# Kernel optimization log

Hardware: AMD Instinct MI355X
Metric: run time of the kernel (lower is better)

## Reference

```python
import math
import jax, jax.numpy as jnp
from jax import lax

D_MODEL = 1024
BATCH = 1
SEQ = 16384
DEPTH = 1
DEC_BATCH = 8
DEC_SEQ = 8192

MIX_WIDTH = D_MODEL
ATTN_WIDTH = D_MODEL // 2
ATTN_HEAD_DIM = 64
ATTN_HEADS = ATTN_WIDTH // ATTN_HEAD_DIM
ATTN_KV_HEADS = 2
ATTN_GROUP = ATTN_HEADS // ATTN_KV_HEADS
KV_DIM = ATTN_KV_HEADS * ATTN_HEAD_DIM
WINDOW = 128
BLOCK = 128
DN_WIDTH = MIX_WIDTH - ATTN_WIDTH
DN_HEAD_DIM = 128
DN_HEADS = DN_WIDTH // DN_HEAD_DIM
CONV_WIDTH = 5
CONV_PAD = CONV_WIDTH // 2
CHUNK = 64
D_FF = 2816
ALPHA = (2.0 * DEPTH) ** 0.25
BETA_INIT = (8.0 * DEPTH) ** -0.25
LN_EPS = 1e-5
RMS_EPS = 1e-6

OFF_AK = ATTN_WIDTH
OFF_AV = OFF_AK + KV_DIM
OFF_DQ = OFF_AV + KV_DIM
OFF_DK = OFF_DQ + DN_WIDTH
OFF_DV = OFF_DK + DN_WIDTH
OFF_Z = OFF_DV + DN_WIDTH
OFF_B = OFF_Z + DN_WIDTH
OFF_A = OFF_B + 2 * DN_HEADS
PROJ_DIM = OFF_A + 2 * DN_HEADS
SPLIT_POINTS = (OFF_AK, OFF_AV, OFF_DQ, OFF_DK, OFF_DV, OFF_Z, OFF_B, OFF_A)


def layer_norm(x, gain, bias):
    xf = x.astype(jnp.float32)
    mu = jnp.mean(xf, axis=-1, keepdims=True)
    var = jnp.mean(jnp.square(xf - mu), axis=-1, keepdims=True)
    y = (xf - mu) * lax.rsqrt(var + LN_EPS) * gain.astype(jnp.float32) + bias.astype(jnp.float32)
    return y.astype(x.dtype)


def swiglu(x, w_in, w_out):
    gate, up = jnp.split(x @ w_in, 2, axis=-1)
    return (jax.nn.silu(gate) * up) @ w_out


def l2norm(t):
    return t * lax.rsqrt(jnp.sum(t * t, axis=-1, keepdims=True) + RMS_EPS)


def windowed_gqa_attention(q, k, v, sink):
    b, l, _ = q.shape
    nb = l // BLOCK
    qb = q.reshape(b, nb, BLOCK, ATTN_KV_HEADS, ATTN_GROUP, ATTN_HEAD_DIM)

    def band(t):
        tp = jnp.pad(t, ((0, 0), (BLOCK, BLOCK), (0, 0)))
        tp = tp.reshape(b, nb + 2, BLOCK, ATTN_KV_HEADS, ATTN_HEAD_DIM)
        return jnp.concatenate([tp[:, :-2], tp[:, 1:-1], tp[:, 2:]], axis=2)

    kb, vb = band(k), band(v)
    scores = jnp.einsum('bnqhgd,bnkhd->bnhgqk', qb, kb,
                        preferred_element_type=jnp.float32) * (ATTN_HEAD_DIM ** -0.5)
    qi = jnp.arange(BLOCK)[:, None]
    kj = jnp.arange(3 * BLOCK)[None, :]
    dist = jnp.abs(qi - kj + BLOCK)
    in_win = dist <= WINDOW
    s_abs = (jnp.arange(nb)[:, None] - 1) * BLOCK + jnp.arange(3 * BLOCK)[None, :]
    in_seq = (s_abs >= 0) & (s_abs < l)
    mask = in_win[None, :, :] & in_seq[:, None, :]
    slopes = 2.0 ** (-8.0 * jnp.arange(1, ATTN_HEADS + 1, dtype=jnp.float32) / ATTN_HEADS)
    alibi = (-slopes[:, None, None] * dist.astype(jnp.float32)[None]).reshape(
        ATTN_KV_HEADS, ATTN_GROUP, BLOCK, 3 * BLOCK)
    logits = jnp.where(mask[None, :, None, None], scores + alibi[None, None], -jnp.inf)
    sink_l = sink.astype(jnp.float32).reshape(ATTN_KV_HEADS, ATTN_GROUP)[None, None, :, :, None, None]
    m = jnp.maximum(jnp.max(logits, axis=-1, keepdims=True), sink_l)
    p = jnp.exp(logits - m)
    probs = p / (jnp.sum(p, axis=-1, keepdims=True) + jnp.exp(sink_l - m))
    out = jnp.einsum('bnhgqk,bnkhd->bnqhgd', probs.astype(vb.dtype), vb)
    return out.reshape(b, l, ATTN_WIDTH)


def short_conv(x, w):
    c = x.shape[-1]
    return lax.conv_general_dilated(x, w[:, None, :], window_strides=(1,),
                                    padding=[(CONV_PAD, CONV_PAD)],
                                    dimension_numbers=('NWC', 'WIO', 'NWC'),
                                    feature_group_count=c)


def gated_delta_chunked(q, k, v, g, beta):
    b, h, l, dk = q.shape
    dv = v.shape[-1]
    nc = l // CHUNK
    q = q.reshape(b, h, nc, CHUNK, dk)
    k = k.reshape(b, h, nc, CHUNK, dk)
    v = v.reshape(b, h, nc, CHUNK, dv)
    gc = jnp.cumsum(g.reshape(b, h, nc, CHUNK), axis=-1)
    beta = beta.reshape(b, h, nc, CHUNK)
    idx = jnp.arange(CHUNK)
    incl = idx[:, None] >= idx[None, :]
    strict = idx[:, None] > idx[None, :]
    diff = gc[..., :, None] - gc[..., None, :]
    decay = jnp.where(incl, jnp.exp(jnp.where(incl, diff, 0.0)), 0.0)
    k_beta = k * beta[..., None]
    m = jnp.where(strict, jnp.einsum('bhnid,bhnjd->bhnij', k_beta, k) * decay, 0.0)
    a = m + jnp.eye(CHUNK, dtype=m.dtype)
    rhs = jnp.concatenate([v * beta[..., None], k_beta * jnp.exp(gc)[..., None]], axis=-1)
    sol = lax.linalg.triangular_solve(a, rhs, left_side=True, lower=True, unit_diagonal=True)
    u, w = sol[..., :dv], sol[..., dv:]
    attn = jnp.where(incl, jnp.einsum('bhnid,bhnjd->bhnij', q, k) * decay, 0.0)
    q_dec = q * jnp.exp(gc)[..., None]
    k_dec = k * jnp.exp(gc[..., -1:] - gc)[..., None]
    g_last = jnp.exp(gc[..., -1])

    def step(state, xs):
        q_c, k_c, u_c, w_c, attn_c, gl_c = xs
        v_new = u_c - jnp.einsum('bhcd,bhde->bhce', w_c, state)
        o_c = (jnp.einsum('bhcd,bhde->bhce', q_c, state)
               + jnp.einsum('bhij,bhje->bhie', attn_c, v_new))
        state = state * gl_c[..., None, None] + jnp.einsum('bhcd,bhce->bhde', k_c, v_new)
        return state, o_c

    xs = tuple(jnp.moveaxis(t, 2, 0) for t in (q_dec, k_dec, u, w, attn, g_last))
    s0 = jnp.zeros((b, h, dk, dv), jnp.float32)
    _, o = lax.scan(step, s0, xs)
    return jnp.moveaxis(o, 0, 2).reshape(b, h, l, dv)


def hybrid_mixer(x, w_in, conv_w, sink, a_log, dt_bias, norm_gain, w_out):
    b, l, _ = x.shape
    proj = x @ w_in
    aq, ak, av, dq, dk_, dv_, z, bb, aa = jnp.split(proj, SPLIT_POINTS, axis=-1)
    o_attn = windowed_gqa_attention(aq, ak, av, sink)
    qkv = jax.nn.silu(short_conv(jnp.concatenate([dq, dk_, dv_], axis=-1), conv_w))
    dq, dk_, dv_ = jnp.split(qkv, 3, axis=-1)

    def heads(t):
        return t.reshape(b, l, DN_HEADS, DN_HEAD_DIM).transpose(0, 2, 1, 3).astype(jnp.float32)

    q = l2norm(heads(dq)) * (DN_HEAD_DIM ** -0.5)
    k = l2norm(heads(dk_))
    v = heads(dv_)
    beta = jax.nn.sigmoid(bb.astype(jnp.float32)).reshape(b, l, 2, DN_HEADS).transpose(2, 0, 3, 1)
    a_in = aa.astype(jnp.float32).reshape(b, l, 2, DN_HEADS).transpose(2, 0, 3, 1)
    g = -jnp.exp(a_log.astype(jnp.float32))[:, None, :, None] * jax.nn.softplus(
        a_in + dt_bias.astype(jnp.float32)[:, None, :, None])
    o_fwd = gated_delta_chunked(q, k, v, g[0], beta[0])
    o_bwd = jnp.flip(gated_delta_chunked(jnp.flip(q, 2), jnp.flip(k, 2), jnp.flip(v, 2),
                                         jnp.flip(g[1], 2), jnp.flip(beta[1], 2)), 2)
    o = (o_fwd + o_bwd).transpose(0, 2, 1, 3)
    zg = z.astype(jnp.float32).reshape(b, l, DN_HEADS, DN_HEAD_DIM)
    o = (o * lax.rsqrt(jnp.mean(o * o, axis=-1, keepdims=True) + RMS_EPS)
         * norm_gain.astype(jnp.float32) * jax.nn.silu(zg))
    o_dn = o.reshape(b, l, DN_WIDTH).astype(x.dtype)
    return jnp.concatenate([o_attn, o_dn], axis=-1) @ w_out


def setup_inputs(seed: int = 0) -> dict:
    key = jax.random.key(seed)
    ks = jax.random.split(key, 16)
    f32 = jnp.float32
    x_prompt = jax.random.normal(ks[0], (BATCH, SEQ, D_MODEL), f32)
    x_sample = jax.random.normal(ks[1], (DEC_BATCH, DEC_SEQ, D_MODEL), f32)
    ffn1_w_in = jax.random.normal(ks[2], (DEPTH, D_MODEL, 2 * D_FF), f32) * (D_MODEL ** -0.5) * BETA_INIT
    ffn1_w_out = jax.random.normal(ks[3], (DEPTH, D_FF, D_MODEL), f32) * (D_FF ** -0.5) * BETA_INIT
    col_scale = jnp.concatenate([
        jnp.ones((OFF_AV,), f32), jnp.full((KV_DIM,), BETA_INIT, f32),
        jnp.ones((OFF_DV - OFF_DQ,), f32), jnp.full((DN_WIDTH,), BETA_INIT, f32),
        jnp.ones((PROJ_DIM - OFF_Z,), f32)])
    w_in = jax.random.normal(ks[4], (DEPTH, D_MODEL, PROJ_DIM), f32) * (D_MODEL ** -0.5) * col_scale
    conv_w = jax.random.normal(ks[5], (DEPTH, CONV_WIDTH, 3 * DN_WIDTH), f32) * (CONV_WIDTH ** -0.5)
    attn_sink = jax.random.normal(ks[6], (DEPTH, ATTN_HEADS), f32) * 0.5
    dn_a_log = jnp.log(jax.random.uniform(ks[7], (DEPTH, 2, DN_HEADS), f32, 1.0, 16.0))
    dt = jnp.exp(jax.random.uniform(ks[8], (DEPTH, 2, DN_HEADS), f32, math.log(1e-3), math.log(1e-1)))
    dn_dt_bias = dt + jnp.log(-jnp.expm1(-dt))
    dn_norm_gain = 1.0 + 0.02 * jax.random.normal(ks[9], (DEPTH, DN_HEAD_DIM), f32)
    w_out = jax.random.normal(ks[10], (DEPTH, MIX_WIDTH, D_MODEL), f32) * (MIX_WIDTH ** -0.5) * BETA_INIT
    ffn2_w_in = jax.random.normal(ks[11], (DEPTH, D_MODEL, 2 * D_FF), f32) * (D_MODEL ** -0.5) * BETA_INIT
    ffn2_w_out = jax.random.normal(ks[12], (DEPTH, D_FF, D_MODEL), f32) * (D_FF ** -0.5) * BETA_INIT
    ln_gain = 1.0 + 0.02 * jax.random.normal(ks[13], (DEPTH, 3, D_MODEL), f32)
    ln_bias = 0.02 * jax.random.normal(ks[14], (DEPTH, 3, D_MODEL), f32)
    return {"x_prompt": x_prompt, "x_sample": x_sample,
            "ffn1_w_in": ffn1_w_in, "ffn1_w_out": ffn1_w_out,
            "w_in": w_in, "conv_w": conv_w, "attn_sink": attn_sink,
            "dn_a_log": dn_a_log, "dn_dt_bias": dn_dt_bias, "dn_norm_gain": dn_norm_gain,
            "w_out": w_out, "ffn2_w_in": ffn2_w_in, "ffn2_w_out": ffn2_w_out,
            "ln_gain": ln_gain, "ln_bias": ln_bias}


def reference(x_prompt, x_sample, ffn1_w_in, ffn1_w_out, w_in, conv_w, attn_sink,
              dn_a_log, dn_dt_bias, dn_norm_gain, w_out, ffn2_w_in, ffn2_w_out,
              ln_gain, ln_bias):
    def trunk(x):
        for i in range(DEPTH):
            x = layer_norm(ALPHA * x + 0.5 * swiglu(x, ffn1_w_in[i], ffn1_w_out[i]),
                           ln_gain[i, 0], ln_bias[i, 0])
            x = layer_norm(ALPHA * x + hybrid_mixer(x, w_in[i], conv_w[i], attn_sink[i],
                                                   dn_a_log[i], dn_dt_bias[i],
                                                   dn_norm_gain[i], w_out[i]),
                           ln_gain[i, 1], ln_bias[i, 1])
            x = layer_norm(ALPHA * x + 0.5 * swiglu(x, ffn2_w_in[i], ffn2_w_out[i]),
                           ln_gain[i, 2], ln_bias[i, 2])
        return x

    y_prompt = trunk(x_prompt)
    y_sample = trunk(x_sample)
    return (y_prompt, y_sample)
```

## Files before the change

### kernel.hip

```cpp
#include <hip/hip_runtime.h>
#include <hip/hip_cooperative_groups.h>
#include <cstdio>
#include <cstdint>
#include <cmath>
namespace cg = cooperative_groups;
namespace pg8 {
#define PG8_LAS __attribute__((address_space(3)))
typedef unsigned short bf16_t;
typedef short bf16x8 __attribute__((ext_vector_type(8)));
typedef float f32x4 __attribute__((ext_vector_type(4)));
typedef unsigned u32x4 __attribute__((ext_vector_type(4)));
constexpr int BM = 256, BK = 64, HALF = 128, HTB = HALF * BK * 2  , STAGE_BYTES = 8 * HTB, NXCD = 8, WGM = 8;

__host__ __device__ __forceinline__ int lds_byte(int r, int c) { const int st = (r >> 4) * 2 + (c >> 5), rr = r & 15, cc = c & 31, ob = rr * 64 + cc * 2; return st * 1024 + (ob ^ (((ob >> 9) & 1) << 5)); }
__host__ __device__ __forceinline__ void stage_rc(int b, int& R, int& C) { const int st = b / 1024, sb = b % 1024, swz = sb ^ (((sb >> 9) & 1) << 5); R = (st >> 1) * 16 + swz / 64; C = (st & 1) * 32 + (swz % 64) / 2; }
__host__ __device__ __forceinline__ int perm32(int rho) { const int n = rho >> 4, i = rho & 15; return 8 * (i >> 2) + 4 * n + (i & 3); }

struct Unit { int pm, pn; };
struct Gemm { const bf16_t* A; const bf16_t* Bt; int M, N, K; };

struct StaticOrder {
    int nM, nN, nwg, G, c;
    __host__ __device__ void init(int M, int N, int G_, int c_) { nM = M / BM; nN = N / BM; nwg = nM * nN; G = G_; c = c_; }
    __host__ __device__ bool next(int i, Unit& u) const {
// ... 249 lines not shown
#pragma unroll
    for (int j = 0; j < 4; ++j) { const int n = (lane >> 3) + 8 * j; const LAS float* s = scr + (8 * c) * 33 + n;
        u32x4 o; o.x = cvtpk(s[0 * 33], s[1 * 33]); o.y = cvtpk(s[2 * 33], s[3 * 33]); o.z = cvtpk(s[4 * 33], s[5 * 33]); o.w = cvtpk(s[6 * 33], s[7 * 33]);
        *(u32x4*)(WT + (size_t)(r0 + n) * K + k0 + 8 * c) = o; }
    asm volatile("s_waitcnt lgkmcnt(0)" ::: "memory");
}
__device__ __forceinline__ void phase_p0(const Params& P, LAS unsigned char* lds, int gw, int NGW, int wave, int lane) {
    LAS float* scr = (LAS float*)(lds + wave * 16384);
    unsigned char* ws = P.ws;
    constexpr int I_1IN = (DM / 64) * (2 * DFF / 32), I_1OUT = (DFF / 64) * (DM / 32), I_IN = (DM / 64) * (NPROJ / 32), I_OUT = (DM / 64) * (DM / 32);
    constexpr int NITEMS = 2 * I_1IN + 2 * I_1OUT + I_IN + I_OUT;
    for (int it = gw; it < NITEMS; it += NGW) {
        int r = it;
        if (r < I_1IN) { p0_transpose_item(P.in[2], DM, 2 * DFF, 2 * DFF, (bf16*)(ws + WS_W1IN), 1, scr, r, lane); continue; } r -= I_1IN;
        if (r < I_1IN) { p0_transpose_item(P.in[11], DM, 2 * DFF, 2 * DFF, (bf16*)(ws + WS_W2IN), 1, scr, r, lane); continue; } r -= I_1IN;
        if (r < I_1OUT) { p0_transpose_item(P.in[3], DFF, DM, DM, (bf16*)(ws + WS_W1OUT), 0, scr, r, lane); continue; } r -= I_1OUT;
        if (r < I_1OUT) { p0_transpose_item(P.in[12], DFF, DM, DM, (bf16*)(ws + WS_W2OUT), 0, scr, r, lane); continue; } r -= I_1OUT;
        if (r < I_IN) { p0_transpose_item(P.in[4], DM, PROJ, NPROJ, (bf16*)(ws + WS_WIN), 0, scr, r, lane); continue; } r -= I_IN;
        p0_transpose_item(P.in[10], DM, DM, DM, (bf16*)(ws + WS_WOUT), 0, scr, r, lane);
    }
    bf16* XB = (bf16*)(ws + WS_XB);
    for (int m = gw; m < TT; m += NGW) {
        const float* xr = (m < SEQ0) ? P.in[0] + (size_t)m * DM : P.in[1] + (size_t)(m - SEQ0) * DM;
#pragma unroll
        for (int j = 0; j < 4; ++j) { const f32x4 v = *((const f32x4*)xr + lane + 64 * j); u32x2 o; o.x = cvtpk(v.x, v.y); o.y = cvtpk(v.z, v.w); *((u32x2*)(XB + (size_t)m * DM) + lane + 64 * j) = o; }
    }
}

__device__ __forceinline__ void phase_ln(float* io, bf16* XB, const float* gain, const float* bias, bool wr_bf, int gw, int NGW, int lane) {
    f32x4 gv[4], bv[4];
#pragma unroll
    for (int j = 0; j < 4; ++j) { gv[j] = *((const f32x4*)gain + lane + 64 * j); bv[j] = *((const f32x4*)bias + lane + 64 * j); }
    for (int m = gw; m < TT; m += NGW) {
        f32x4* xr = (f32x4*)(io + (size_t)m * DM) + lane;
        f32x4 v[4]; float s = 0.f;
#pragma unroll
        for (int j = 0; j < 4; ++j) { v[j] = xr[64 * j]; s += (v[j].x + v[j].y) + (v[j].z + v[j].w); }
        const float mean = wave_sum(s) * (1.f / DM); float s2 = 0.f;
#pragma unroll
        for (int j = 0; j < 4; ++j) { v[j] = v[j] - mean; s2 += (v[j].x * v[j].x + v[j].y * v[j].y) + (v[j].z * v[j].z + v[j].w * v[j].w); }
        const float rstd = 1.f / sqrtf(wave_sum(s2) * (1.f / DM) + LN_EPS);
#pragma unroll
        for (int j = 0; j < 4; ++j) { const f32x4 y = v[j] * rstd * gv[j] + bv[j]; xr[64 * j] = y;
            if (wr_bf) { u32x2 o; o.x = cvtpk(y.x, y.y); o.y = cvtpk(y.z, y.w); *((u32x2*)(XB + (size_t)m * DM) + lane + 64 * j) = o; } }
    }
}

constexpr int AT_KSTR = 144;
constexpr int AT_VSTR = 784;
constexpr int AT_K = 0, AT_V = 384 * AT_KSTR;
__device__ __forceinline__ void phase_attn(const bf16* AQKV, bf16* XB, const float* sink, LAS unsigned char* lds, int tid, int wave, int lane) {
    const int ql = lane & 31, hi = lane >> 5;
    for (int unit = blockIdx.x; unit < (TT / 128) * 2; unit += gridDim.x) {
        const int blk = unit >> 1, kvh = unit & 1, r0 = blk * 128;
        int s0, L; seq_of(r0, s0, L);
        __syncthreads();
        for (int c = tid; c < 384 * 8; c += NT) {
            const int kk = c >> 3, ch = c & 7, arow = r0 - 128 + kk;
            const bool valid = arow >= s0 && arow < s0 + L;
            u32x4 kv = {0u, 0u, 0u, 0u}, vv = {0u, 0u, 0u, 0u};
            if (valid) { const bf16* rp = AQKV + (size_t)arow * 768 + 64 * kvh + 8 * ch; kv = *(const u32x4*)(rp + 512); vv = *(const u32x4*)(rp + 640); }
            lds_st<u32x4>(lds, AT_K + kk * AT_KSTR + ch * 16, kv);
#pragma unroll
            for (int e = 0; e < 8; ++e) { const unsigned w = vv[e >> 1]; lds_st<unsigned short>(lds, AT_V + (8 * ch + e) * AT_VSTR + kk * 2, (unsigned short)((e & 1) ? (w >> 16) : (w & 0xffffu))); }
        }
        __syncthreads();
#pragma unroll 1
        for (int gi = 0; gi < 2; ++gi) {
            const int gq = wave * 2 + gi, hl = gq >> 2, qq = gq & 3, hq = 4 * kvh + hl;
            const int qrow = r0 + 32 * qq + ql;
            bf16x8 qf[4];
#pragma unroll
            for (int ks = 0; ks < 4; ++ks) qf[ks] = *(const bf16x8*)(AQKV + (size_t)qrow * 768 + 64 * hq + 16 * ks + 8 * hi);
            const float slope2 = exp2f(-(float)(hq + 1)) * LOG2E;
            float m = sink[hq] * LOG2E, l = 1.0f;
            f32x16 o0, o1;
#pragma unroll
            for (int r = 0; r < 16; ++r) { o0[r] = 0.f; o1[r] = 0.f; }
#pragma unroll 1
            for (int jt = qq; jt <= qq + 8; ++jt) {
                f32x16 s;
#pragma unroll
                for (int r = 0; r < 16; ++r) s[r] = 0.f;
#pragma unroll
                for (int ks = 0; ks < 4; ++ks) { const bf16x8 kf = lds_ld<bf16x8>(lds, AT_K + (32 * jt + ql) * AT_KSTR + (16 * ks + 8 * hi) * 2); s = MFMA32(kf, qf[ks], s); }
                float mx = m;
#pragma unroll
                for (int r = 0; r < 16; ++r) {
                    const int kk = 32 * jt + crow(r, hi); const int dist = 128 + 32 * qq + ql - kk; const int ad = dist < 0 ? -dist : dist; const int arow = r0 - 128 + kk;
                    const bool valid = (ad <= 128) && (arow >= s0) && (arow < s0 + L);
                    const float lg = valid ? (s[r] * (0.125f * LOG2E) - slope2 * (float)ad) : -INFINITY;
                    s[r] = lg; mx = fmaxf(mx, lg);
                }
                mx = fmaxf(mx, __shfl_xor(mx, 32));
                const float corr = exp2f(m - mx); m = mx;
                float rs = 0.f;
#pragma unroll
                for (int r = 0; r < 16; ++r) { const float p = exp2f(s[r] - mx); s[r] = p; rs += p; }
                rs += __shfl_xor(rs, 32);
                l = l * corr + rs;
#pragma unroll
                for (int r = 0; r < 16; ++r) { o0[r] *= corr; o1[r] *= corr; }
#pragma unroll
                for (int si = 0; si < 2; ++si) {
                    u32x4 pw; pw.x = cvtpk(s[8 * si + 0], s[8 * si + 1]); pw.y = cvtpk(s[8 * si + 2], s[8 * si + 3]); pw.z = cvtpk(s[8 * si + 4], s[8 * si + 5]); pw.w = cvtpk(s[8 * si + 6], s[8 * si + 7]);
                    const bf16x8 pb = __builtin_bit_cast(bf16x8, pw);
                    const int kofs = (32 * jt + 16 * si + 4 * hi) * 2;
                    { const u32x2 lo = lds_ld<u32x2>(lds, AT_V + ql * AT_VSTR + kofs), hh = lds_ld<u32x2>(lds, AT_V + ql * AT_VSTR + kofs + 16);
                      u32x4 va; va.x = lo.x; va.y = lo.y; va.z = hh.x; va.w = hh.y; o0 = MFMA32(__builtin_bit_cast(bf16x8, va), pb, o0); }
                    { const u32x2 lo = lds_ld<u32x2>(lds, AT_V + (32 + ql) * AT_VSTR + kofs), hh = lds_ld<u32x2>(lds, AT_V + (32 + ql) * AT_VSTR + kofs + 16);
                      u32x4 va; va.x = lo.x; va.y = lo.y; va.z = hh.x; va.w = hh.y; o1 = MFMA32(__builtin_bit_cast(bf16x8, va), pb, o1); }
                }
            }
            const float inv = 1.0f / l;
            bf16* orow = XB + (size_t)qrow * DM + 64 * hq + 4 * hi;
#pragma unroll
            for (int g = 0; g < 4; ++g) {
                u32x2 w0, w1;
                w0.x = cvtpk(o0[4 * g] * inv, o0[4 * g + 1] * inv); w0.y = cvtpk(o0[4 * g + 2] * inv, o0[4 * g + 3] * inv);
                w1.x = cvtpk(o1[4 * g] * inv, o1[4 * g + 1] * inv); w1.y = cvtpk(o1[4 * g + 2] * inv, o1[4 * g + 3] * inv);
                *(u32x2*)(orow + 8 * g) = w0; *(u32x2*)(orow + 32 + 8 * g) = w1;
            }
        }
    }
}

__device__ __forceinline__ void phase_conv(const bf16* DQKV, const float* convw, bf16* QN, bf16* KN, bf16* V2, int gw, int NGW, int lane) {
    for (int item = gw; item < (TT / 8) * 12; item += NGW) {
        const int tg = item / 12, ph = item - tg * 12, p = ph >> 2, h = ph & 3, t0 = tg * 8;
        int s0, L; seq_of(t0, s0, L);
        const int col = p * 512 + h * 128 + 2 * lane;
        float w0[5], w1[5];
#pragma unroll
        for (int j = 0; j < 5; ++j) { const pg8::f32x2 wv = *(const pg8::f32x2*)(convw + j * 1536 + col); w0[j] = wv.x; w1[j] = wv.y; }
        float x0[12], x1[12];
#pragma unroll
        for (int i = 0; i < 12; ++i) { const int t = t0 - 2 + i; unsigned u = 0u; if (t >= s0 && t < s0 + L) u = *(const unsigned*)(DQKV + (size_t)t * 1536 + col); x0[i] = bf2f((unsigned short)(u & 0xffffu)); x1[i] = bf2f((unsigned short)(u >> 16)); }
        bf16* dst = (p == 0) ? QN : (p == 1 ? KN : V2);
#pragma unroll
        for (int tt = 0; tt < 8; ++tt) {
            float y0 = 0.f, y1 = 0.f;
#pragma unroll
            for (int j = 0; j < 5; ++j) { y0 += w0[j] * x0[tt + j]; y1 += w1[j] * x1[tt + j]; }
            y0 = silu_f(y0); y1 = silu_f(y1);
            if (p < 2) { const float ss = wave_sum(y0 * y0 + y1 * y1); const float sc = rsqrtf(ss + RMS_EPS) * (p == 0 ? 0.08838834764831845f : 1.0f); y0 *= sc; y1 *= sc; }
            const int t = t0 + tt;
            *(unsigned*)(dst + ((size_t)(t >> 6) * 4 + h) * 8192 + (t & 63) * 128 + 2 * lane) = cvtpk(y0, y1);
        }
    }
}

constexpr int PB_QS = 0, PB_KS = 17408, PB_GK = 34816, PB_GQ = 51456, PB_KT = 68096, PB_VT = 86528, PB_MP = 104960, PB_SM = 139776;
constexpr int PB_TT = 0;
__device__ __forceinline__ void phase_prepb(const Params& P, LAS unsigned char* lds, int tid, int wave, int lane) {
    unsigned char* ws = P.ws;
    const bf16* QN = (const bf16*)(ws + WS_QN); bf16* KN = (bf16*)(ws + WS_KN); bf16* V2 = (bf16*)(ws + WS_V2);
    const float* BA = (const float*)(ws + WS_BA); float* GC = (float*)(ws + WS_GC);
    const int ql = lane & 31, hi = lane >> 5;
    for (int unit = blockIdx.x; unit < (TT / 64) * 4; unit += gridDim.x) {
        const int cidx = unit >> 2, h = unit & 3, row0 = cidx * 64;
        const size_t slot = (size_t)unit * 8192;
        __syncthreads();
#pragma unroll
        for (int i = 0; i < 2; ++i) {
            const int c = tid + i * NT, row = c >> 4, ch = c & 15;
            const u32x4 qv = *(const u32x4*)(QN + slot + row * 128 + 8 * ch), kv = *(const u32x4*)(KN + slot + row * 128 + 8 * ch), vv = *(const u32x4*)(V2 + slot + row * 128 + 8 * ch);
            lds_st<u32x4>(lds, PB_QS + row * 272 + ch * 16, qv); lds_st<u32x4>(lds, PB_KS + row * 272 + ch * 16, kv);
#pragma unroll
            for (int e = 0; e < 8; ++e) {
                const unsigned wk = kv[e >> 1], wv = vv[e >> 1];
                lds_st<unsigned short>(lds, PB_KT + (8 * ch + e) * 144 + row * 2, (unsigned short)((e & 1) ? (wk >> 16) : (wk & 0xffffu)));
                lds_st<unsigned short>(lds, PB_VT + (8 * ch + e) * 144 + row * 2, (unsigned short)((e & 1) ? (wv >> 16) : (wv & 0xffffu)));
            }
        }
        if (tid < 128) {
            const int d = tid >> 6, i = tid & 63;
            const float bval = BA[(size_t)(row0 + i) * 16 + 4 * d + h], aval = BA[(size_t)(row0 + i) * 16 + 8 + 4 * d + h];
            const float beta = 1.0f / (1.0f + __expf(-bval));
            const float xs = aval + P.in[8][4 * d + h];
            const float sp = xs > 20.f ? xs : log1pf(__expf(xs));
            float g = -__expf(P.in[7][4 * d + h]) * sp;
#pragma unroll
            for (int o = 1; o < 64; o <<= 1) { const float up = __shfl_up(g, o), dn = __shfl_down(g, o); if (d == 0) { if (i >= o) g += up; } else { if (i + o < 64) g += dn; } }
            lds_st<float>(lds, PB_SM + (d * 64 + i) * 4, beta);
            lds_st<float>(lds, PB_SM + 512 + (d * 64 + i) * 4, g);
            GC[((size_t)d * TT + row0 + i) * 4 + h] = g;
        }
        __syncthreads();
        {
            const int mat = wave >> 2, rt = (wave >> 1) & 1, ct = wave & 1;
            const int xs = mat ? PB_QS : PB_KS;
            f32x16 acc;
#pragma unroll
            for (int r = 0; r < 16; ++r) acc[r] = 0.f;
#pragma unroll
            for (int ks = 0; ks < 8; ++ks) { const bf16x8 a = lds_ld<bf16x8>(lds, xs + (32 * rt + ql) * 272 + (16 * ks + 8 * hi) * 2), b = lds_ld<bf16x8>(lds, PB_KS + (32 * ct + ql) * 272 + (16 * ks + 8 * hi) * 2); acc = MFMA32(a, b, acc); }
            const int go = mat ? PB_GQ : PB_GK;
#pragma unroll
            for (int r = 0; r < 16; ++r) lds_st<float>(lds, go + ((32 * rt + crow(r, hi)) * 65 + 32 * ct + ql) * 4, acc[r]);
        }
        __syncthreads();
        {
            const int i = tid >> 3, jb = (tid & 7) * 8;
#pragma unroll
            for (int d = 0; d < 2; ++d) {
                const float gi = lds_ld<float>(lds, PB_SM + 512 + (d * 64 + i) * 4), bi = lds_ld<float>(lds, PB_SM + (d * 64 + i) * 4);
                float av[8];
#pragma unroll
                for (int e = 0; e < 8; ++e) {
                    const int j = jb + e; const bool strict = d ? (j > i) : (j < i); const bool incl = strict || (j == i);
                    const float gj = lds_ld<float>(lds, PB_SM + 512 + (d * 64 + j) * 4);
                    const float dec = __expf(incl ? gi - gj : 0.f);
                    const float gk = lds_ld<float>(lds, PB_GK + (i * 65 + j) * 4), gq = lds_ld<float>(lds, PB_GQ + (i * 65 + j) * 4);
                    const float mv = strict ? bi * gk * dec : 0.f; av[e] = incl ? gq * dec : 0.f;
                    const int ip = d ? 63 - i : i, jp = d ? 63 - j : j;
                    lds_st<float>(lds, PB_MP + ((d * 64 + ip) * 68 + jp) * 4, mv);
                }
                u32x4 w; w.x = cvtpk(av[0], av[1]); w.y = cvtpk(av[2], av[3]); w.z = cvtpk(av[4], av[5]); w.w = cvtpk(av[6], av[7]);
                *(u32x4*)(V2 + slot + d * 4096 + i * 64 + jb) = w;
            }
        }
        __syncthreads();
        if (wave < 2) {
            const int d = wave;
            const int mb = PB_MP + d * 64 * 68 * 4;
            lds_st<float>(lds, mb + lane * 4, lane == 0 ? 1.f : 0.f);
#pragma unroll 1
            for (int i = 1; i < 64; ++i) {
                float acc = (lane == i) ? 1.f : 0.f;
                const int nq = (i + 3) >> 2;
#pragma unroll 2
                for (int kq = 0; kq < nq; ++kq) {
                    const f32x4 mv = lds_ld<f32x4>(lds, mb + (i * 68 + 4 * kq) * 4);
                    const float t0 = lds_ld<float>(lds, mb + ((4 * kq + 0) * 68 + lane) * 4), t1 = lds_ld<float>(lds, mb + ((4 * kq + 1) * 68 + lane) * 4);
                    const float t2 = lds_ld<float>(lds, mb + ((4 * kq + 2) * 68 + lane) * 4), t3 = lds_ld<float>(lds, mb + ((4 * kq + 3) * 68 + lane) * 4);
                    acc -= mv[0] * t0; acc -= mv[1] * t1; acc -= mv[2] * t2; acc -= mv[3] * t3;
                }
                asm volatile("s_waitcnt lgkmcnt(0)" ::: "memory");
                lds_st<float>(lds, mb + (i * 68 + lane) * 4, acc);
            }
            asm volatile("s_waitcnt lgkmcnt(0)" ::: "memory");
            const int k = d ? 63 - lane : lane;
            const float su = lds_ld<float>(lds, PB_SM + (d * 64 + k) * 4);
            const float sw = su * __expf(lds_ld<float>(lds, PB_SM + 512 + (d * 64 + k) * 4));
#pragma unroll 4
            for (int ip = 0; ip < 64; ++ip) {
                const int i = d ? 63 - ip : ip;
                const float tv = lds_ld<float>(lds, mb + (ip * 68 + lane) * 4);
                const unsigned pk = cvtpk(tv * su, tv * sw);
                lds_st<unsigned short>(lds, PB_TT + (2 * d) * 9216 + i * 144 + k * 2, (unsigned short)(pk & 0xffffu));
                lds_st<unsigned short>(lds, PB_TT + (2 * d + 1) * 9216 + i * 144 + k * 2, (unsigned short)(pk >> 16));
            }
        }
        __syncthreads();
        {
            const int d = wave >> 2, pt = (wave >> 1) & 1, rt = wave & 1;
            bf16x8 tf[4];
#pragma unroll
            for (int ks = 0; ks < 4; ++ks) tf[ks] = lds_ld<bf16x8>(lds, PB_TT + (2 * d + pt) * 9216 + (32 * rt + ql) * 144 + (16 * ks + 8 * hi) * 2);
            bf16* dstb = (bf16*)(ws + (pt == 0 ? (d ? WS_UB : WS_UF) : (d ? WS_WB : WS_WF))) + slot;
            const int xo = pt == 0 ? PB_VT : PB_KT;
#pragma unroll 1
            for (int ct = 0; ct < 4; ++ct) {
                f32x16 acc;
#pragma unroll
                for (int r = 0; r < 16; ++r) acc[r] = 0.f;
#pragma unroll
                for (int ks = 0; ks < 4; ++ks) { const bf16x8 xf = lds_ld<bf16x8>(lds, xo + (32 * ct + ql) * 144 + (16 * ks + 8 * hi) * 2); acc = (pt == 0) ? MFMA32(tf[ks], xf, acc) : MFMA32(xf, tf[ks], acc); }
#pragma unroll
                for (int g = 0; g < 4; ++g) {
                    u32x2 w; w.x = cvtpk(acc[4 * g], acc[4 * g + 1]); w.y = cvtpk(acc[4 * g + 2], acc[4 * g + 3]);
                    if (pt == 0) *(u32x2*)(dstb + (32 * ct + ql) * 64 + 32 * rt + 8 * g + 4 * hi) = w;
                    else *(u32x2*)(dstb + (32 * rt + ql) * 128 + 32 * ct + 8 * g + 4 * hi) = w;
                }
            }
#pragma unroll
            for (int i = 0; i < 2; ++i) { const int c = tid + i * NT, dk = c >> 3, ch = c & 7; *(u32x4*)(KN + slot + dk * 64 + 8 * ch) = lds_ld<u32x4>(lds, PB_KT + dk * 144 + ch * 16); }
        }
    }
}

constexpr int SC_W = 0, SC_Q = 16384, SC_KT = 32768, SC_A = 49152, SC_UT = 57344, SC_GC = 61440, SC_BUF = 61696;
constexpr int SC_ST = 2 * SC_BUF, SC_V1 = SC_ST + 8192, SC_V2 = SC_V1 + 4096;
__device__ __forceinline__ int sw256(int row, int ch) { return row * 256 + ((ch ^ (row & 15)) << 4); }
__device__ __forceinline__ int sw128(int row, int ch) { return row * 128 + ((ch ^ (row & 7)) << 4); }
struct ScanRegs { u32x4 w[2], q[2], kt[2], a, ut; float gc; };
__device__ __forceinline__ void scan_load(ScanRegs& R, const unsigned char* ws, int cidx, int h, int d, int e, int tid) {
    const size_t slot = ((size_t)cidx * 4 + h) * 8192;
    const bf16* Wp = (const bf16*)(ws + (d ? WS_WB : WS_WF)) + slot; const bf16* Qp = (const bf16*)(ws + WS_QN) + slot; const bf16* Kp = (const bf16*)(ws + WS_KN) + slot;
    const bf16* Ap = (const bf16*)(ws + WS_V2) + slot + d * 4096; const bf16* Up = (const bf16*)(ws + (d ? WS_UB : WS_UF)) + slot + (32 * e) * 64;
#pragma unroll
    for (int i = 0; i < 2; ++i) { const int c = tid + i * NT; R.w[i] = *(const u32x4*)(Wp + c * 8); R.q[i] = *(const u32x4*)(Qp + c * 8); R.kt[i] = *(const u32x4*)(Kp + c * 8); }
    R.a = *(const u32x4*)(Ap + tid * 8);
    if (tid < 256) R.ut = *(const u32x4*)(Up + tid * 8);
    if (tid < 64) R.gc = ((const float*)(ws + WS_GC))[((size_t)d * TT + (size_t)cidx * 64 + tid) * 4 + h];
}
__device__ __forceinline__ void scan_store(const ScanRegs& R, LAS unsigned char* lds, int buf, int tid) {
    const int b = buf * SC_BUF;
#pragma unroll
    for (int i = 0; i < 2; ++i) { const int c = tid + i * NT;
        lds_st<u32x4>(lds, b + SC_W + sw256(c >> 4, c & 15), R.w[i]); lds_st<u32x4>(lds, b + SC_Q + sw256(c >> 4, c & 15), R.q[i]); lds_st<u32x4>(lds, b + SC_KT + sw128(c >> 3, c & 7), R.kt[i]); }
    lds_st<u32x4>(lds, b + SC_A + sw128(tid >> 3, tid & 7), R.a);
    if (tid < 256) lds_st<u32x4>(lds, b + SC_UT + sw128(tid >> 3, tid & 7), R.ut);
    if (tid < 64) lds_st<float>(lds, b + SC_GC + tid * 4, R.gc);
}
__device__ __forceinline__ void phase_scan(const Params& P, LAS unsigned char* lds, int tid, int wave, int lane) {
    unsigned char* ws = P.ws;
    bf16* XB = (bf16*)(ws + WS_XB); bf16* OB = (bf16*)(ws + WS_OB);
    const int ql = lane & 31, hi = lane >> 5;
    for (int it = blockIdx.x; it < 288; it += gridDim.x) {
        int seq, rem;
        if (it < 224) { seq = 1 + (it >> 5); rem = it & 31; } else if (it < 256) { seq = 0; rem = it - 224; } else { const int sc = it - 32; seq = 1 + (sc >> 5); rem = sc & 31; }
        const int h = rem >> 3, d = (rem >> 2) & 1, e = rem & 3;
        const int s0 = seq == 0 ? 0 : SEQ0 + (seq - 1) * SEQS, L = seq == 0 ? SEQ0 : SEQS, nc = L / 64, c0 = s0 / 64;
        __syncthreads();
        f32x16 S;
#pragma unroll
        for (int r = 0; r < 16; ++r) S[r] = 0.f;
        for (int i = tid; i < 8192 / 16; i += NT) lds_st<u32x4>(lds, SC_ST + i * 16, (u32x4){0u, 0u, 0u, 0u});
        ScanRegs R;
        scan_load(R, ws, c0 + (d ? nc - 1 : 0), h, d, e, tid);
        scan_store(R, lds, 0, tid);
        __syncthreads();
#pragma unroll 1
        for (int t = 0; t < nc; ++t) {
            const int cidx = c0 + (d ? nc - 1 - t : t), row0 = cidx * 64;
            const int b = (t & 1) * SC_BUF;
            if (t + 1 < nc) scan_load(R, ws, c0 + (d ? nc - 2 - t : t + 1), h, d, e, tid);
            const float gcl = lds_ld<float>(lds, b + SC_GC + (d ? 0 : 63) * 4);
            f32x16 acc;
#pragma unroll
            for (int r = 0; r < 16; ++r) acc[r] = 0.f;
            const int rt = wave & 1;
            if (wave < 4) {
                const int ao = b + (wave < 2 ? SC_W : SC_Q);
#pragma unroll
                for (int ks = 0; ks < 8; ++ks) { const bf16x8 a = lds_ld<bf16x8>(lds, ao + sw256(32 * rt + ql, 2 * ks + hi)), bb = lds_ld<bf16x8>(lds, SC_ST + sw256(ql, 2 * ks + hi)); acc = MFMA32(a, bb, acc); }
            }
            if (wave < 2) {
#pragma unroll
                for (int g = 0; g < 4; ++g) {
                    const int tk = 32 * rt + 8 * g + 4 * hi;
                    const u32x2 uu = lds_ld<u32x2>(lds, b + SC_UT + sw128(ql, tk >> 3) + (tk & 7) * 2);
                    const f32x4 gcv = lds_ld<f32x4>(lds, b + SC_GC + tk * 4);
                    const float v0 = bf2f((unsigned short)(uu.x & 0xffffu)) - acc[4 * g], v1 = bf2f((unsigned short)(uu.x >> 16)) - acc[4 * g + 1];
                    const float v2 = bf2f((unsigned short)(uu.y & 0xffffu)) - acc[4 * g + 2], v3 = bf2f((unsigned short)(uu.y >> 16)) - acc[4 * g + 3];
                    u32x2 w1, w2; w1.x = cvtpk(v0, v1); w1.y = cvtpk(v2, v3);
                    w2.x = cvtpk(v0 * __expf(gcl - gcv[0]), v1 * __expf(gcl - gcv[1])); w2.y = cvtpk(v2 * __expf(gcl - gcv[2]), v3 * __expf(gcl - gcv[3]));
                    lds_st<u32x2>(lds, SC_V1 + sw128(ql, tk >> 3) + (tk & 7) * 2, w1); lds_st<u32x2>(lds, SC_V2 + sw128(ql, tk >> 3) + (tk & 7) * 2, w2);
                }
            }
            __syncthreads();
            if (wave == 2 || wave == 3) {
#pragma unroll
                for (int g = 0; g < 4; ++g) { const int tk = 32 * rt + 8 * g + 4 * hi; const f32x4 gcv = lds_ld<f32x4>(lds, b + SC_GC + tk * 4);
#pragma unroll
                    for (int x = 0; x < 4; ++x) acc[4 * g + x] *= __expf(gcv[x]); }
#pragma unroll
                for (int ks = 0; ks < 4; ++ks) { const bf16x8 a = lds_ld<bf16x8>(lds, b + SC_A + sw128(32 * rt + ql, 2 * ks + hi)), bb = lds_ld<bf16x8>(lds, SC_V1 + sw128(ql, 2 * ks + hi)); acc = MFMA32(a, bb, acc); }
                bf16* op = d ? OB + (size_t)row0 * 512 + 128 * h + 32 * e + ql : XB + (size_t)row0 * DM + 512 + 128 * h + 32 * e + ql;
                const int ost = d ? 512 : DM;
#pragma unroll
                for (int r = 0; r < 16; ++r) op[(size_t)(32 * rt + crow(r, hi)) * ost] = (bf16)(cvtpk(acc[r], 0.f) & 0xffffu);
            } else if (wave >= 4) {
                const int dkt = wave - 4; const float gl = __expf(gcl);
#pragma unroll
                for (int r = 0; r < 16; ++r) S[r] *= gl;
#pragma unroll
                for (int ks = 0; ks < 4; ++ks) { const bf16x8 a = lds_ld<bf16x8>(lds, b + SC_KT + sw128(32 * dkt + ql, 2 * ks + hi)), bb = lds_ld<bf16x8>(lds, SC_V2 + sw128(ql, 2 * ks + hi)); S = MFMA32(a, bb, S); }
#pragma unroll
                for (int g = 0; g < 4; ++g) { u32x2 w; w.x = cvtpk(S[4 * g], S[4 * g + 1]); w.y = cvtpk(S[4 * g + 2], S[4 * g + 3]); const int dk = 32 * dkt + 8 * g + 4 * hi; lds_st<u32x2>(lds, SC_ST + sw256(ql, dk >> 3) + (dk & 7) * 2, w); }
            }
            if (t + 1 < nc) scan_store(R, lds, (t + 1) & 1, tid);
            __syncthreads();
        }
    }
}

__device__ __forceinline__ void phase_gate(const Params& P, int gw, int NGW, int lane) {
    unsigned char* ws = P.ws;
    bf16* XB = (bf16*)(ws + WS_XB); const bf16* OB = (const bf16*)(ws + WS_OB); const bf16* Z = (const bf16*)(ws + WS_Z);
    float gn[8];
#pragma unroll
    for (int x = 0; x < 8; ++x) gn[x] = P.in[9][8 * (lane & 15) + x];
    for (int m = gw; m < TT; m += NGW) {
        bf16* xp = XB + (size_t)m * DM + 512 + 8 * lane;
        const u32x4 a = *(const u32x4*)xp, b = *(const u32x4*)(OB + (size_t)m * 512 + 8 * lane), z = *(const u32x4*)(Z + (size_t)m * 512 + 8 * lane);
        float o[8]; float ss = 0.f;
#pragma unroll
        for (int x = 0; x < 4; ++x) { o[2 * x] = bf2f((unsigned short)(a[x] & 0xffffu)) + bf2f((unsigned short)(b[x] & 0xffffu)); o[2 * x + 1] = bf2f((unsigned short)(a[x] >> 16)) + bf2f((unsigned short)(b[x] >> 16)); ss += o[2 * x] * o[2 * x] + o[2 * x + 1] * o[2 * x + 1]; }
        ss += __shfl_xor(ss, 1); ss += __shfl_xor(ss, 2); ss += __shfl_xor(ss, 4); ss += __shfl_xor(ss, 8);
        const float rs = rsqrtf(ss * (1.0f / 128.0f) + RMS_EPS);
        u32x4 w;
#pragma unroll
        for (int x = 0; x < 4; ++x) { const float z0 = bf2f((unsigned short)(z[x] & 0xffffu)), z1 = bf2f((unsigned short)(z[x] >> 16)); w[x] = cvtpk(o[2 * x] * rs * gn[2 * x] * silu_f(z0), o[2 * x + 1] * rs * gn[2 * x + 1] * silu_f(z1)); }
        *(u32x4*)xp = w;
    }
}

__global__ void __launch_bounds__(NT, 2) fwd_megakernel(Params P) {
    extern __shared__ __attribute__((aligned(16))) unsigned char lds_raw[];
    LAS unsigned char* lds = (LAS unsigned char*)lds_raw;
    cg::grid_group grid = cg::this_grid();
    const int tid = threadIdx.x, lane = tid & 63, wave = __builtin_amdgcn_readfirstlane(tid >> 6);
    const int G = gridDim.x, gw = blockIdx.x * 8 + wave, NGW = G * 8;
    unsigned char* ws = P.ws;
    bf16* XB = (bf16*)(ws + WS_XB); bf16* H = (bf16*)(ws + WS_P);
    float* out = P.out;

#ifndef SKIP_P0
    phase_p0(P, lds, gw, NGW, wave, lane);
#endif
    grid.sync();
    { pg8::Gemm g{XB, (const bf16*)(ws + WS_W1IN), TT, 2 * DFF, DM}; pg8::StaticOrder S; S.init(TT, 2 * DFF, G, (int)blockIdx.x);
      pg8::EpiSwiglu E{H, DFF}; pg8::gemm_phase<pg8::EpiSwiglu, pg8::StaticOrder, true, true>(lds, g, S, E); }
    grid.sync();
    { pg8::Gemm g{H, (const bf16*)(ws + WS_W1OUT), TT, DM, DFF}; pg8::StaticOrder S; S.init(TT, DM, G, (int)blockIdx.x);
      pg8::EpiResid E{P.in[0], P.in[1], SEQ0, out, ALPHA, 0.5f}; pg8::gemm_phase<pg8::EpiResid, pg8::StaticOrder, true, true>(lds, g, S, E); }
    grid.sync();
    phase_ln(out, XB, P.in[13], P.in[14], true, gw, NGW, lane);
    grid.sync();
    { pg8::Gemm g{XB, (const bf16*)(ws + WS_WIN), TT, NPROJ, DM}; pg8::StaticOrder S; S.init(TT, NPROJ, G, (int)blockIdx.x);
      pg8::EpiProj E{(bf16*)(ws + WS_AQKV), (bf16*)(ws + WS_DQKV), (bf16*)(ws + WS_Z), (float*)(ws + WS_BA)}; pg8::gemm_phase<pg8::EpiProj, pg8::StaticOrder, true, true>(lds, g, S, E); }
    grid.sync();
#ifndef SKIP_ATTN
    phase_attn((const bf16*)(ws + WS_AQKV), XB, P.in[6], lds, tid, wave, lane);
#endif
#ifndef SKIP_CONV
    phase_conv((const bf16*)(ws + WS_DQKV), P.in[5], (bf16*)(ws + WS_QN), (bf16*)(ws + WS_KN), (bf16*)(ws + WS_V2), gw, NGW, lane);
#endif
    grid.sync();
#ifndef SKIP_PREPB
    phase_prepb(P, lds, tid, wave, lane);
#endif
    grid.sync();
#ifndef SKIP_SCAN
    phase_scan(P, lds, tid, wave, lane);
#endif
    grid.sync();
#ifndef SKIP_GATE
    phase_gate(P, gw, NGW, lane);
#endif
    grid.sync();
    { pg8::Gemm g{XB, (const bf16*)(ws + WS_WOUT), TT, DM, DM}; pg8::StaticOrder S; S.init(TT, DM, G, (int)blockIdx.x);
      pg8::EpiResid E{out, out, TT, out, ALPHA, 1.0f}; pg8::gemm_phase<pg8::EpiResid, pg8::StaticOrder, true, true>(lds, g, S, E); }
    grid.sync();
    phase_ln(out, XB, P.in[13] + DM, P.in[14] + DM, true, gw, NGW, lane);
    grid.sync();
    { pg8::Gemm g{XB, (const bf16*)(ws + WS_W2IN), TT, 2 * DFF, DM}; pg8::StaticOrder S; S.init(TT, 2 * DFF, G, (int)blockIdx.x);
      pg8::EpiSwiglu E{H, DFF}; pg8::gemm_phase<pg8::EpiSwiglu, pg8::StaticOrder, true, true>(lds, g, S, E); }
    grid.sync();
    { pg8::Gemm g{H, (const bf16*)(ws + WS_W2OUT), TT, DM, DFF}; pg8::StaticOrder S; S.init(TT, DM, G, (int)blockIdx.x);
      pg8::EpiResid E{out, out, TT, out, ALPHA, 0.5f}; pg8::gemm_phase<pg8::EpiResid, pg8::StaticOrder, true, true>(lds, g, S, E); }
    grid.sync();
    phase_ln(out, XB, P.in[13] + 2 * DM, P.in[14] + 2 * DM, false, gw, NGW, lane);
}

extern "C" void kernel_launch(void* const* d_in, const int* in_sizes, int n_in, void* d_out, int out_size, void* d_ws, size_t ws_size, hipStream_t stream) {
    static int grid = 0;
    if (grid == 0) {
        if (n_in != 15 || out_size != TT * DM || ws_size < WS_END) { fprintf(stderr, "kernel_launch: unexpected shapes (n_in %d, out %d, ws %zu)\n", n_in, out_size, ws_size); grid = -1; return; }
        int dev = 0, cus = 0, per_cu = 0;
        hipGetDevice(&dev); hipDeviceGetAttribute(&cus, hipDeviceAttributeMultiprocessorCount, dev);
        if (hipFuncSetAttribute((const void*)fwd_megakernel, hipFuncAttributeMaxDynamicSharedMemorySize, LDS_BYTES) != hipSuccess) { fprintf(stderr, "kernel_launch: hipFuncSetAttribute failed\n"); grid = -1; return; }
        if (hipOccupancyMaxActiveBlocksPerMultiprocessor(&per_cu, (const void*)fwd_megakernel, NT, LDS_BYTES) != hipSuccess || per_cu < 1) { fprintf(stderr, "kernel_launch: occupancy query says %d\n", per_cu); per_cu = 1; }
        (void)hipGetLastError();
        grid = cus;
    }
    if (grid < 0) return;
    Params p{};
    for (int i = 0; i < 15; ++i) p.in[i] = (const float*)d_in[i];
    p.out = (float*)d_out; p.ws = (unsigned char*)d_ws;
    void* args[] = {&p};
    hipError_t e = hipLaunchCooperativeKernel((const void*)fwd_megakernel, dim3(grid), dim3(NT), args, LDS_BYTES, stream);
    if (e != hipSuccess) fprintf(stderr, "cooperative launch failed: %s (grid %d)\n", hipGetErrorString(e), grid);
}
```

Before: 6.262 ms.

## Replace serial triangular inverse in prep phase with blocked register solve plus MFMA

The per-chunk unit-lower-triangular inverse in the DeltaNet prep phase used to run as a 64-step serial forward substitution, with every step reading and writing LDS. It is now split into two 32x32 diagonal blocks solved in registers by four waves. The off-diagonal block is then formed with fp32 32x32x2 MFMAs, and a fully parallel pass scales and packs the result to bf16 with vector LDS stores. beta*exp(g) is also precomputed once into LDS. Extra probe paths, off by default behind macros, duplicate phases to time them.

```diff
diff --git a/kernel.hip b/kernel.hip
--- a/kernel.hip
+++ b/kernel.hip
@@ -425,12 +425,13 @@
 
 constexpr int PB_QS = 0, PB_KS = 17408, PB_GK = 34816, PB_GQ = 51456, PB_KT = 68096, PB_VT = 86528, PB_MP = 104960, PB_SM = 139776;
 constexpr int PB_TT = 0;
-__device__ __forceinline__ void phase_prepb(const Params& P, LAS unsigned char* lds, int tid, int wave, int lane) {
+__device__ __forceinline__ void phase_prepb(const Params& P, LAS unsigned char* lds, int tid0, int wave, int lane0) {
     unsigned char* ws = P.ws;
     const bf16* QN = (const bf16*)(ws + WS_QN); bf16* KN = (bf16*)(ws + WS_KN); bf16* V2 = (bf16*)(ws + WS_V2);
     const float* BA = (const float*)(ws + WS_BA); float* GC = (float*)(ws + WS_GC);
-    const int ql = lane & 31, hi = lane >> 5;
     for (int unit = blockIdx.x; unit < (TT / 64) * 4; unit += gridDim.x) {
+        int zz; asm volatile("v_mov_b32 %0, 0" : "=v"(zz));
+        const int tid = tid0 + zz, lane = lane0 + zz, ql = lane & 31, hi = lane >> 5;
         const int cidx = unit >> 2, h = unit & 3, row0 = cidx * 64;
         const size_t slot = (size_t)unit * 8192;
         __syncthreads();
@@ -457,6 +458,7 @@
             for (int o = 1; o < 64; o <<= 1) { const float up = __shfl_up(g, o), dn = __shfl_down(g, o); if (d == 0) { if (i >= o) g += up; } else { if (i + o < 64) g += dn; } }
             lds_st<float>(lds, PB_SM + (d * 64 + i) * 4, beta);
             lds_st<float>(lds, PB_SM + 512 + (d * 64 + i) * 4, g);
+            lds_st<float>(lds, PB_SM + 1024 + (d * 64 + i) * 4, beta * __expf(g));
             GC[((size_t)d * TT + row0 + i) * 4 + h] = g;
         }
         __syncthreads();
@@ -494,35 +496,55 @@
             }
         }
         __syncthreads();
+        if (wave < 4) {
+            const int d = wave >> 1, blk = wave & 1, cl = lane & 31;
+            int mbv; asm volatile("v_mov_b32 %0, %1" : "=v"(mbv) : "s"(PB_MP + d * 64 * 68 * 4 + blk * 32 * 69 * 4));
+            float tc[32];
+#pragma unroll
+            for (int i = 0; i < 32; ++i) {
+                float acc = (cl == i) ? 1.f : 0.f;
+#pragma unroll
+                for (int kq = 0; kq < (i + 3) / 4; ++kq) {
+                    const f32x4 mv = lds_ld<f32x4>(lds, mbv + (i * 68 + 4 * kq) * 4);
+#pragma unroll
+                    for (int e = 0; e < 4; ++e) if (4 * kq + e < i) acc -= mv[e] * tc[4 * kq + e];
+                }
+                tc[i] = acc;
+                asm volatile("" : "+v"(tc[i]) :: "memory");
+            }
+            if (lane < 32) {
+#pragma unroll
+                for (int i = 0; i < 32; ++i) lds_st<float>(lds, mbv + (i * 68 + cl) * 4, tc[i]);
+            }
+        }
+        __syncthreads();
         if (wave < 2) {
-            const int d = wave;
-            const int mb = PB_MP + d * 64 * 68 * 4;
-            lds_st<float>(lds, mb + lane * 4, lane == 0 ? 1.f : 0.f);
-#pragma unroll 1
-            for (int i = 1; i < 64; ++i) {
-                float acc = (lane == i) ? 1.f : 0.f;
-                const int nq = (i + 3) >> 2;
-#pragma unroll 2
-                for (int kq = 0; kq < nq; ++kq) {
-                    const f32x4 mv = lds_ld<f32x4>(lds, mb + (i * 68 + 4 * kq) * 4);
-                    const float t0 = lds_ld<float>(lds, mb + ((4 * kq + 0) * 68 + lane) * 4), t1 = lds_ld<float>(lds, mb + ((4 * kq + 1) * 68 + lane) * 4);
-                    const float t2 = lds_ld<float>(lds, mb + ((4 * kq + 2) * 68 + lane) * 4), t3 = lds_ld<float>(lds, mb + ((4 * kq + 3) * 68 + lane) * 4);
-                    acc -= mv[0] * t0; acc -= mv[1] * t1; acc -= mv[2] * t2; acc -= mv[3] * t3;
-                }
-                asm volatile("s_waitcnt lgkmcnt(0)" ::: "memory");
-                lds_st<float>(lds, mb + (i * 68 + lane) * 4, acc);
-            }
+            const int d = wave; const int mb = PB_MP + d * 64 * 68 * 4;
+            f32x16 X, Y;
+#pragma unroll
+            for (int r = 0; r < 16; ++r) { X[r] = 0.f; Y[r] = 0.f; }
+#pragma unroll
+            for (int s2 = 0; s2 < 16; ++s2) { const float a = lds_ld<float>(lds, mb + ((32 + ql) * 68 + 2 * s2 + hi) * 4), bq = lds_ld<float>(lds, mb + ((2 * s2 + hi) * 68 + ql) * 4); X = __builtin_amdgcn_mfma_f32_32x32x2f32(a, bq, X, 0, 0, 0); }
+#pragma unroll
+            for (int s2 = 0; s2 < 16; ++s2) { const float a = lds_ld<float>(lds, mb + ((32 + ql) * 68 + 32 + crow(s2, hi)) * 4); Y = __builtin_amdgcn_mfma_f32_32x32x2f32(a, X[s2], Y, 0, 0, 0); }
             asm volatile("s_waitcnt lgkmcnt(0)" ::: "memory");
-            const int k = d ? 63 - lane : lane;
-            const float su = lds_ld<float>(lds, PB_SM + (d * 64 + k) * 4);
-            const float sw = su * __expf(lds_ld<float>(lds, PB_SM + 512 + (d * 64 + k) * 4));
-#pragma unroll 4
-            for (int ip = 0; ip < 64; ++ip) {
-                const int i = d ? 63 - ip : ip;
-                const float tv = lds_ld<float>(lds, mb + (ip * 68 + lane) * 4);
-                const unsigned pk = cvtpk(tv * su, tv * sw);
-                lds_st<unsigned short>(lds, PB_TT + (2 * d) * 9216 + i * 144 + k * 2, (unsigned short)(pk & 0xffffu));
-                lds_st<unsigned short>(lds, PB_TT + (2 * d + 1) * 9216 + i * 144 + k * 2, (unsigned short)(pk >> 16));
+#pragma unroll
+            for (int r = 0; r < 16; ++r) lds_st<float>(lds, mb + ((32 + crow(r, hi)) * 68 + ql) * 4, -Y[r]);
+        }
+        __syncthreads();
+        {
+            const int d = tid >> 8, i = (tid >> 2) & 63, kb = (tid & 3) * 16;
+            const int ip = d ? 63 - i : i; const int mb = PB_MP + d * 64 * 68 * 4;
+            float tu[16], tw[16];
+#pragma unroll
+            for (int x = 0; x < 16; ++x) { const int k = kb + x, kp = d ? 63 - k : k; const float tv = lds_ld<float>(lds, mb + (ip * 68 + kp) * 4);
+                const float su = lds_ld<float>(lds, PB_SM + (d * 64 + k) * 4), sw = lds_ld<float>(lds, PB_SM + 1024 + (d * 64 + k) * 4); tu[x] = tv * su; tw[x] = tv * sw; }
+#pragma unroll
+            for (int hq = 0; hq < 2; ++hq) {
+                u32x4 a, b;
+#pragma unroll
+                for (int x = 0; x < 4; ++x) { a[x] = cvtpk(tu[8 * hq + 2 * x], tu[8 * hq + 2 * x + 1]); b[x] = cvtpk(tw[8 * hq + 2 * x], tw[8 * hq + 2 * x + 1]); }
+                lds_st<u32x4>(lds, PB_TT + (2 * d) * 9216 + i * 144 + (kb + 8 * hq) * 2, a); lds_st<u32x4>(lds, PB_TT + (2 * d + 1) * 9216 + i * 144 + (kb + 8 * hq) * 2, b);
             }
         }
         __syncthreads();
@@ -684,10 +706,21 @@
 #ifndef SKIP_P0
     phase_p0(P, lds, gw, NGW, wave, lane);
 #endif
+#ifdef PROBE_P02
+    phase_p0(P, lds, gw, NGW, wave, lane);
+#endif
     grid.sync();
     { pg8::Gemm g{XB, (const bf16*)(ws + WS_W1IN), TT, 2 * DFF, DM}; pg8::StaticOrder S; S.init(TT, 2 * DFF, G, (int)blockIdx.x);
       pg8::EpiSwiglu E{H, DFF}; pg8::gemm_phase<pg8::EpiSwiglu, pg8::StaticOrder, true, true>(lds, g, S, E); }
     grid.sync();
+#ifdef PROBE_UP2
+    { pg8::Gemm g{XB, (const bf16*)(ws + WS_W1IN), TT, 2 * DFF, DM}; pg8::StaticOrder S; S.init(TT, 2 * DFF, G, (int)blockIdx.x);
+      pg8::EpiSwiglu E{H, DFF}; pg8::gemm_phase<pg8::EpiSwiglu, pg8::StaticOrder, true, true>(lds, g, S, E); }
+    grid.sync();
+#endif
+#ifdef PROBE_SYNC10
+    for (int q = 0; q < 10; ++q) grid.sync();
+#endif
     { pg8::Gemm g{H, (const bf16*)(ws + WS_W1OUT), TT, DM, DFF}; pg8::StaticOrder S; S.init(TT, DM, G, (int)blockIdx.x);
       pg8::EpiResid E{P.in[0], P.in[1], SEQ0, out, ALPHA, 0.5f}; pg8::gemm_phase<pg8::EpiResid, pg8::StaticOrder, true, true>(lds, g, S, E); }
     grid.sync();
@@ -699,15 +732,25 @@
 #ifndef SKIP_ATTN
     phase_attn((const bf16*)(ws + WS_AQKV), XB, P.in[6], lds, tid, wave, lane);
 #endif
+#ifdef PROBE_ATTN2
+    phase_attn((const bf16*)(ws + WS_AQKV), XB, P.in[6], lds, tid, wave, lane);
+#endif
 #ifndef SKIP_CONV
     phase_conv((const bf16*)(ws + WS_DQKV), P.in[5], (bf16*)(ws + WS_QN), (bf16*)(ws + WS_KN), (bf16*)(ws + WS_V2), gw, NGW, lane);
 #endif
+#ifdef PROBE_CONV2
+    phase_conv((const bf16*)(ws + WS_DQKV), P.in[5], (bf16*)(ws + WS_QN), (bf16*)(ws + WS_KN), (bf16*)(ws + WS_V2), gw, NGW, lane);
+#endif
     grid.sync();
 #ifndef SKIP_PREPB
     phase_prepb(P, lds, tid, wave, lane);
 #endif
     grid.sync();
 #ifndef SKIP_SCAN
+    phase_scan(P, lds, tid, wave, lane);
+#endif
+#ifdef PROBE_SCAN2
+    grid.sync();
     phase_scan(P, lds, tid, wave, lane);
 #endif
     grid.sync();
```

Measured after the change: 5.539 ms. 1.13x faster.
